# Kernel tuning notes

Hardware: AMD Instinct MI355X
Metric: run time of the kernel (lower is better)

## Reference

```python
"""One layer of a chunk-causal hybrid streaming-encoder trunk.

Input  x: (BATCH, SEQ, D_MODEL) float32 frames.
Output y: (BATCH, SEQ, D_MODEL) after one hybrid layer and a final RMSNorm.

N_META learned meta tokens are prepended (their own leading chunk) and dropped at the end.
Layer = x + W_out( sigmoid(g_A) * P_A(RWKV7(u)) + sigmoid(g_B) * P_B(DSA(u)) ),  u = RMSNorm(x)
        x + ConvGLU-FFN(RMSNorm(x))
Both mixers read columns of one combined input projection of u.
"""
import jax, jax.numpy as jnp
from jax import lax
import numpy as np

D_MODEL = 4096
BATCH = 1
SEQ = 16384
DEPTH = 1

CHUNK = 64
N_META = 16
Q_BLOCK = 128
MAX_TOPK = 256
NORM_EPS = 1e-6

A_HEAD_DIM = 64
A_WIDTH = D_MODEL // 2
A_HEADS = A_WIDTH // A_HEAD_DIM
A_DECAY_LORA = 96
A_ICLR_LORA = 96
A_GATE_LORA = 256
A_GN_EPS = 64e-5
A_SIZES = (A_WIDTH, A_WIDTH, A_WIDTH, A_DECAY_LORA, A_ICLR_LORA, A_GATE_LORA)
A_COLS = sum(A_SIZES)

B_HEAD_DIM = 128
B_WIDTH = D_MODEL // 2
B_HEADS = B_WIDTH // B_HEAD_DIM
B_KV_RANK = 512
IDX_HEADS = 32
IDX_DIM = 64
IDX_EPS = 1e-6
B_SIZES = (B_WIDTH, B_KV_RANK, IDX_HEADS * IDX_DIM, IDX_DIM, IDX_HEADS)
B_COLS = sum(B_SIZES)
IN_COLS = A_COLS + B_COLS

D_FF = 11008
CONV_W = 3


def rmsnorm(x, w, eps=NORM_EPS):
    xf = x.astype(jnp.float32)
    y = xf * lax.rsqrt(jnp.mean(xf * xf, axis=-1, keepdims=True) + eps)
    return (y * w.astype(jnp.float32)).astype(x.dtype)


def layernorm(x, w, b, eps):
    xf = x.astype(jnp.float32)
    mu = jnp.mean(xf, axis=-1, keepdims=True)
    var = jnp.mean(jnp.square(xf - mu), axis=-1, keepdims=True)
    y = (xf - mu) * lax.rsqrt(var + eps)
    return (y * w.astype(jnp.float32) + b.astype(jnp.float32)).astype(x.dtype)


def split_cols(z, sizes):
    return jnp.split(z, [int(c) for c in np.cumsum(sizes)[:-1]], axis=-1)


def chunk_ids(n):
    p = jnp.arange(n)
    return jnp.where(p < N_META, 0, 1 + (p - N_META) // CHUNK)


def causal_dwconv(x, w, b):
    k_w = w.shape[0]
    L = x.shape[1]
    xp = jnp.pad(x, ((0, 0), (k_w - 1, 0), (0, 0)))
    return sum(xp[:, i:i + L] * w[i] for i in range(k_w)) + b


def rwkv7_mix(za, mu, w0, w2, a0, a2, g2, k_k, k_a, r_k, ln_w, ln_b):
    """RWKV-7 time mixing on its projection columns za: (B, L, A_COLS) -> (B, L, A_WIDTH)."""
    f32 = jnp.float32
    B, L, _ = za.shape
    prev = jnp.pad(za, ((0, 0), (1, 0), (0, 0)))[:, :-1]
    zs = za + (prev - za) * mu
    r, k, v, w_lo, a_lo, g_lo = split_cols(zs, A_SIZES)
    w = -jax.nn.softplus(-(w0 + jnp.tanh(w_lo) @ w2)) - 0.5
    decay = jnp.exp(-jnp.exp(w.astype(f32)))
    a = jax.nn.sigmoid(a0 + a_lo @ a2)
    g = jax.nn.sigmoid(g_lo) @ g2

    def heads(t):
        return t.reshape(B, L, A_HEADS, A_HEAD_DIM)

    kk = heads(k * k_k).astype(f32)
    kk = kk * lax.rsqrt(jnp.sum(kk * kk, axis=-1, keepdims=True) + 1e-12)
    k = k * (1.0 + (a - 1.0) * k_a)
    rh, kh, vh, ah = heads(r).astype(f32), heads(k).astype(f32), heads(v).astype(f32), heads(a).astype(f32)
    bb = kk * ah

    def step(S, inp):
        r_t, d_t, k_t, v_t, kk_t, b_t = inp
        S = (S * d_t[:, :, None, :]
             - jnp.einsum('bhvk,bhk->bhv', S, kk_t)[..., None] * b_t[:, :, None, :]
             + v_t[..., None] * k_t[:, :, None, :])
        return S, jnp.einsum('bhvk,bhk->bhv', S, r_t)

    xs = tuple(jnp.moveaxis(t, 1, 0) for t in (rh, heads(decay), kh, vh, kk, bb))
    S0 = jnp.zeros((B, A_HEADS, A_HEAD_DIM, A_HEAD_DIM), f32)
    _, y = lax.scan(step, S0, xs)
    y = jnp.moveaxis(y, 0, 1)
    mu_y = jnp.mean(y, axis=-1, keepdims=True)
    var_y = jnp.mean(jnp.square(y - mu_y), axis=-1, keepdims=True)
    y = ((y - mu_y) * lax.rsqrt(var_y + A_GN_EPS)).reshape(B, L, A_WIDTH)
    y = y * ln_w.astype(f32) + ln_b.astype(f32)
    bonus = jnp.sum(rh * kh * r_k.astype(f32), axis=-1, keepdims=True) * vh
    y = (y + bonus.reshape(B, L, A_WIDTH)) * g.astype(f32)
    return y.astype(za.dtype)


def dsa_mix(zb, kv_norm_w, w_uk, w_uv, idx_ln_w, idx_ln_b, topk):
    """DSA sparse attention on its projection columns zb: (B, L, B_COLS) -> (B, L, B_WIDTH)."""
    f32 = jnp.float32
    B, L, _ = zb.shape
    q, c_kv, q_idx, k_idx, w_idx = split_cols(zb, B_SIZES)
    c_kv = rmsnorm(c_kv, kv_norm_w)
    k_idx = layernorm(k_idx, idx_ln_w, idx_ln_b, IDX_EPS)
    w_idx = w_idx * (IDX_HEADS ** -0.5 * IDX_DIM ** -0.5)
    n_blk = -(-L // Q_BLOCK)
    Lp = n_blk * Q_BLOCK

    def blocks(t):
        pad = [(0, 0), (0, Lp - L)] + [(0, 0)] * (t.ndim - 2)
        t = jnp.pad(t, pad)
        return jnp.moveaxis(t.reshape((B, n_blk, Q_BLOCK) + t.shape[2:]), 1, 0)

    q_blk = blocks(q.reshape(B, L, B_HEADS, B_HEAD_DIM))
    qi_blk = blocks(q_idx.reshape(B, L, IDX_HEADS, IDX_DIM))
    wi_blk = blocks(w_idx)
    cid = chunk_ids(Lp)
    cid_q = cid.reshape(n_blk, Q_BLOCK)
    cid_k = cid[:L]
    scale = B_HEAD_DIM ** -0.5
    k_idx_f = k_idx.astype(f32)

    def one_block(args):
        qb, qib, wib, cq = args
        rel = jax.nn.relu(jnp.einsum('bqhd,bsd->bqhs', qib.astype(f32), k_idx_f))
        score = jnp.einsum('bqhs,bqh->bqs', rel, wib.astype(f32))
        admissible = cid_k[None, None, :] <= cq[None, :, None]
        score = jnp.where(admissible, score, -jnp.inf)
        sel_score, sel_idx = lax.top_k(score, topk)
        valid = sel_score > -jnp.inf
        c_sel = jax.vmap(lambda c, i: c[i])(c_kv, sel_idx)
        q_lat = jnp.einsum('bqhd,hrd->bqhr', qb, w_uk)
        logits = jnp.einsum('bqhr,bqkr->bqhk', q_lat, c_sel).astype(f32) * scale
        logits = jnp.where(valid[:, :, None, :], logits, -jnp.inf)
        p = jax.nn.softmax(logits, axis=-1).astype(c_sel.dtype)
        o_lat = jnp.einsum('bqhk,bqkr->bqhr', p, c_sel)
        return jnp.einsum('bqhr,hrd->bqhd', o_lat, w_uv)

    o = lax.map(one_block, (q_blk, qi_blk, wi_blk, cid_q))
    o = jnp.moveaxis(o, 0, 1).reshape(B, Lp, B_WIDTH)[:, :L]
    return o


def setup_inputs(seed: int = 0) -> dict:
    key = jax.random.key(seed)
    ks = iter(jax.random.split(key, 40))

    def nrm(shape, scale=1.0):
        return jax.random.normal(next(ks), shape, jnp.float32) * scale

    def gain(shape):
        return 1.0 + nrm(shape, 0.05)

    ramp = (jnp.arange(A_WIDTH, dtype=jnp.float32) / (A_WIDTH - 1)) ** 1.5
    conv_base = jnp.array([0.2, 0.3, 1.0], jnp.float32)[None, :, None]
    return {
        "x": nrm((BATCH, SEQ, D_MODEL)),
        "meta_tokens": nrm((N_META, D_MODEL)),
        "norm_mix_w": gain((DEPTH, D_MODEL)),
        "w_in": nrm((DEPTH, D_MODEL, IN_COLS), D_MODEL ** -0.5),
        "mu_shift": jax.random.uniform(next(ks), (DEPTH, A_COLS), jnp.float32),
        "rwkv_w0": -6.0 + 5.0 * ramp[None, :] + nrm((DEPTH, A_WIDTH), 0.1),
        "rwkv_w2": nrm((DEPTH, A_DECAY_LORA, A_WIDTH), 0.1 * A_DECAY_LORA ** -0.5),
        "rwkv_a0": nrm((DEPTH, A_WIDTH), 0.1),
        "rwkv_a2": nrm((DEPTH, A_ICLR_LORA, A_WIDTH), 0.1 * A_ICLR_LORA ** -0.5),
        "rwkv_g2": nrm((DEPTH, A_GATE_LORA, A_WIDTH), A_GATE_LORA ** -0.5),
        "rwkv_k_k": 0.85 + nrm((DEPTH, A_WIDTH), 0.05),
        "rwkv_k_a": 1.0 + nrm((DEPTH, A_WIDTH), 0.05),
        "rwkv_r_k": nrm((DEPTH, A_HEADS, A_HEAD_DIM), 0.1),
        "rwkv_ln_w": gain((DEPTH, A_WIDTH)),
        "rwkv_ln_b": nrm((DEPTH, A_WIDTH), 0.02),
        "kv_norm_w": gain((DEPTH, B_KV_RANK)),
        "w_uk": nrm((DEPTH, B_HEADS, B_KV_RANK, B_HEAD_DIM), B_KV_RANK ** -0.5),
        "w_uv": nrm((DEPTH, B_HEADS, B_KV_RANK, B_HEAD_DIM), B_KV_RANK ** -0.5),
        "idx_ln_w": gain((DEPTH, IDX_DIM)),
        "idx_ln_b": nrm((DEPTH, IDX_DIM), 0.02),
        "w_proj_a": nrm((DEPTH, A_WIDTH, D_MODEL), A_WIDTH ** -0.5),
        "w_proj_b": nrm((DEPTH, B_WIDTH, D_MODEL), B_WIDTH ** -0.5),
        "w_gate": nrm((DEPTH, D_MODEL, 2 * D_MODEL), D_MODEL ** -0.5),
        "w_out": nrm((DEPTH, D_MODEL, D_MODEL), D_MODEL ** -0.5),
        "norm_ffn_w": gain((DEPTH, D_MODEL)),
        "w_ffn_in": nrm((DEPTH, D_MODEL, 2 * D_FF), D_MODEL ** -0.5),
        "ffn_conv_w": conv_base + nrm((DEPTH, CONV_W, 2 * D_FF), 0.1),
        "ffn_conv_b": nrm((DEPTH, 2 * D_FF), 0.02),
        "w_ffn_out": nrm((DEPTH, D_FF, D_MODEL), D_FF ** -0.5),
        "norm_final_w": gain((D_MODEL,)),
    }


def reference(x, meta_tokens, norm_mix_w, w_in, mu_shift, rwkv_w0, rwkv_w2, rwkv_a0, rwkv_a2,
              rwkv_g2, rwkv_k_k, rwkv_k_a, rwkv_r_k, rwkv_ln_w, rwkv_ln_b, kv_norm_w, w_uk, w_uv,
              idx_ln_w, idx_ln_b, w_proj_a, w_proj_b, w_gate, w_out, norm_ffn_w, w_ffn_in,
              ffn_conv_w, ffn_conv_b, w_ffn_out, norm_final_w):
    B = x.shape[0]
    topk = min(MAX_TOPK, SEQ // 4)
    meta = jnp.broadcast_to(meta_tokens[None].astype(x.dtype), (B, N_META, D_MODEL))
    h = jnp.concatenate([meta, x], axis=1)
    for l in range(DEPTH):
        u = rmsnorm(h, norm_mix_w[l])
        z = u @ w_in[l]
        za, zb = z[..., :A_COLS], z[..., A_COLS:]
        ya = rwkv7_mix(za, mu_shift[l], rwkv_w0[l], rwkv_w2[l], rwkv_a0[l], rwkv_a2[l], rwkv_g2[l],
                       rwkv_k_k[l], rwkv_k_a[l], rwkv_r_k[l], rwkv_ln_w[l], rwkv_ln_b[l])
        yb = dsa_mix(zb, kv_norm_w[l], w_uk[l], w_uv[l], idx_ln_w[l], idx_ln_b[l], topk)
        gates = jax.nn.sigmoid(u @ w_gate[l])
        g_a, g_b = gates[..., :D_MODEL], gates[..., D_MODEL:]
        merged = g_a * (ya @ w_proj_a[l]) + g_b * (yb @ w_proj_b[l])
        h = h + merged @ w_out[l]
        u = rmsnorm(h, norm_ffn_w[l])
        zf = causal_dwconv(u @ w_ffn_in[l], ffn_conv_w[l], ffn_conv_b[l])
        zg, zu = zf[..., :D_FF], zf[..., D_FF:]
        h = h + (jax.nn.silu(zg) * zu) @ w_ffn_out[l]
    y = rmsnorm(h, norm_final_w)
    return y[:, N_META:]
```

## Files before the change

### kernel.hip

```cpp
#include <hip/hip_runtime.h>
#include <cstdio>
#include <cstdint>
#define MK_ONE_LAUNCH 1
namespace pg8 {
#define PG8_LAS __attribute__((address_space(3)))
typedef unsigned short bf16_t;
typedef short bf16x8 __attribute__((ext_vector_type(8)));
typedef float f32x4 __attribute__((ext_vector_type(4)));
typedef unsigned u32x4 __attribute__((ext_vector_type(4)));
constexpr int BM = 256, BK = 64, HALF = 128, HTB = HALF * BK * 2  , STAGE_BYTES = 8 * HTB, NXCD = 8, WGM = 8;

__host__ __device__ __forceinline__ int lds_byte(int r, int c) { const int st = (r >> 4) * 2 + (c >> 5), rr = r & 15, cc = c & 31, ob = rr * 64 + cc * 2; return st * 1024 + (ob ^ (((ob >> 9) & 1) << 5)); }
__host__ __device__ __forceinline__ void stage_rc(int b, int& R, int& C) { const int st = b / 1024, sb = b % 1024, swz = sb ^ (((sb >> 9) & 1) << 5); R = (st >> 1) * 16 + swz / 64; C = (st & 1) * 32 + (swz % 64) / 2; }
__host__ __device__ __forceinline__ int perm32(int rho) { const int n = rho >> 4, i = rho & 15; return 8 * (i >> 2) + 4 * n + (i & 3); }

struct Unit { int pm, pn; };
struct Gemm { const bf16_t* A; const bf16_t* Bt; int M, N, K; };

struct StaticOrder {
    int nM, nN, nwg, G, c;
    __host__ __device__ void init(int M, int N, int G_, int c_) { nM = M / BM; nN = N / BM; nwg = nM * nN; G = G_; c = c_; }
    __host__ __device__ bool next(int i, Unit& u) const {
        const long L = (long)i * G + c; if (L >= nwg) return false;
        int wgid = (int)L; { const int q = nwg / NXCD, r = nwg % NXCD, xcd = wgid % NXCD, off = wgid / NXCD; wgid = (xcd < r ? xcd * (q + 1) : r * (q + 1) + (xcd - r) * q) + off; }
// ... 663 lines not shown
                    for (int e = 0; e < 4; ++e) o[e] = ((m0 + e == n ? 1.f : 0.f) - g[e]) * gc;
                    u32x2 w; w.x = cvtpk(o[0], o[1]); w.y = cvtpk(o[2], o[3]);
                    *(u32x2*)(GTP + it8 * 4096 + (size_t)n * 64 + 32 * (tm >> 1) + 8 * q + 4 * (tm & 1)) = w;
                    const f32x4 hh = (j ? h1 : h0) - (j ? u1 : u0);
                    const f32x4 gk = *(const LAS f32x4*)(gam + m0);
                    *(f32x4*)(HT + (it8 * 16 + tm * 4 + (tn0 + j)) * 256 + lane * 4) = hh * gk;
                }
            }
            f32x4 p0 = {0.f, 0.f, 0.f, 0.f}, p1 = p0, y0 = p0, y1 = p0, z0 = p0, z1 = p0;
            mm2(W_t, MRB, tm, tn0, r16, q, p0, p1);
            mm2(V_t, MRK, tm, tn0, r16, q, y0, y1);
            mm2(U0_t, MRB, tm, tn0, r16, q, z0, z1);
#pragma unroll
            for (int j = 0; j < 2; ++j) {
                const int t = (tn0 + j) * 16 + r16, tg = ch * 64 + t;
                const u32x2 o = *(const LAS u32x2*)(Rh_r + t * RS + m0); const f32x4 pm = j ? p1 : p0;
                u32x2 w; w.x = cvtpk(blo(o.x) - pm[0], bhi(o.x) - pm[1]); w.y = cvtpk(blo(o.y) - pm[2], bhi(o.y) - pm[3]);
                *(u32x2*)(PPo + (size_t)item * 4096 + t * 64 + m0) = w;
                if (tg < L) { const f32x4 yy = (j ? y1 : y0) - (j ? z1 : z0); u32x2 wy; wy.x = cvtpk(yy[0], yy[1]); wy.y = cvtpk(yy[2], yy[3]);
                    *(u32x2*)(Y0o + (size_t)tg * A_W + h * 64 + m0) = wy; }
            }
        }
    }
}

__device__ __forceinline__ void rb_chain(const P& p, int G) {
    const int tid = threadIdx.x, lane = tid & 63, wave = __builtin_amdgcn_readfirstlane(tid >> 6), r16 = lane & 15, q = lane >> 4;
    const int cw = blockIdx.x;
    if (cw < 128 && wave == 0) {
        const int h = cw >> 2, vg = cw & 3;
        const bf16_t* GTP = (const bf16_t*)((const unsigned char*)p.out + GTP_OFF); const float* HT = (const float*)((const unsigned char*)p.out + HT_OFF);
        bf16_t* ST = (bf16_t*)(p.ws + WS_ST);
        f32x4 acc[4];
#pragma unroll
        for (int i = 0; i < 4; ++i) acc[i] = (f32x4){0.f, 0.f, 0.f, 0.f};
        bf16x8_t ga[4][2]; f32x4 hv[4];
        {   const size_t it8 = (size_t)h;
#pragma unroll
            for (int i = 0; i < 4; ++i) { hv[i] = *(const f32x4*)(HT + (it8 * 16 + i * 4 + vg) * 256 + lane * 4);
#pragma unroll
                for (int s = 0; s < 2; ++s) ga[i][s] = *(const bf16x8_t*)(GTP + it8 * 4096 + (size_t)(i * 16 + r16) * 64 + s * 32 + q * 8); } }
#pragma unroll 1
        for (int c = 0; c < NCHUNK; ++c) {
            const size_t item = (size_t)c * 32 + h;
            bf16x8_t bfr[2];
            {   unsigned w[8];
#pragma unroll
                for (int i = 0; i < 4; ++i) { w[2 * i] = cvtpk(acc[i][0], acc[i][1]); w[2 * i + 1] = cvtpk(acc[i][2], acc[i][3]);
                    u32x2 o; o.x = w[2 * i]; o.y = w[2 * i + 1]; *(u32x2*)(ST + item * 4096 + (size_t)(vg * 16 + r16) * 64 + i * 16 + q * 4) = o; }
                u32x4 b0 = (u32x4){w[0], w[1], w[2], w[3]}, b1 = (u32x4){w[4], w[5], w[6], w[7]};
                bfr[0] = __builtin_bit_cast(bf16x8_t, b0); bfr[1] = __builtin_bit_cast(bf16x8_t, b1); }
            if (c == NCHUNK - 1) break;
            bf16x8_t gn[4][2]; f32x4 hn[4];
            if (c + 1 < 256) { const size_t it8 = (size_t)(c + 1) * 32 + h;
#pragma unroll
                for (int i = 0; i < 4; ++i) { hn[i] = *(const f32x4*)(HT + (it8 * 16 + i * 4 + vg) * 256 + lane * 4);
#pragma unroll
                    for (int s = 0; s < 2; ++s) gn[i][s] = *(const bf16x8_t*)(GTP + it8 * 4096 + (size_t)(i * 16 + r16) * 64 + s * 32 + q * 8); } }
            else {
#pragma unroll
                for (int i = 0; i < 4; ++i) { hn[i] = hv[i]; gn[i][0] = ga[i][0]; gn[i][1] = ga[i][1]; } }
#pragma unroll
            for (int i = 0; i < 4; ++i) { f32x4 a = hv[i];
                a = __builtin_amdgcn_mfma_f32_16x16x32_bf16(ga[i][0], bfr[0], a, 0, 0, 0);
                a = __builtin_amdgcn_mfma_f32_16x16x32_bf16(ga[i][1], bfr[1], a, 0, 0, 0);
                acc[i] = a; }
#pragma unroll
            for (int i = 0; i < 4; ++i) { hv[i] = hn[i]; ga[i][0] = gn[i][0]; ga[i][1] = gn[i][1]; }
        }
    }
}

__device__ __forceinline__ void rc_out(const P& p, int G) {
    const int tid = threadIdx.x, lane = tid & 63, wave = __builtin_amdgcn_readfirstlane(tid >> 6), r16 = lane & 15, q = lane >> 4;
    const bf16_t* Z = (const bf16_t*)(p.ws + WS_Z); const bf16_t* GGi = (const bf16_t*)(p.ws + WS_GG); const float* BS = (const float*)(p.ws + WS_BS);
    const bf16_t* ST = (const bf16_t*)(p.ws + WS_ST); const bf16_t* PPi = (const bf16_t*)(p.ws + WS_YB); bf16_t* YA = (bf16_t*)(p.ws + WS_YA);
    for (size_t i = (size_t)blockIdx.x * NT + tid; i < (size_t)(MP - L) * A_W / 8; i += (size_t)G * NT) *(u32x4*)(YA + (size_t)L * A_W + i * 8) = (u32x4){0u, 0u, 0u, 0u};
    const int tt = wave & 3;
    for (int item = blockIdx.x * 2 + (wave >> 2); item < NITEM; item += 2 * G) {
        const int ch = item >> 5, h = item & 31;
        const int t = tt * 16 + r16, tg = ch * 64 + t;
        f32x4 acc[4];
#pragma unroll
        for (int i = 0; i < 4; ++i) acc[i] = (f32x4){0.f, 0.f, 0.f, 0.f};
        const bf16_t* sp = ST + (size_t)item * 4096; const bf16_t* pp = PPi + (size_t)item * 4096 + (size_t)t * 64;
#pragma unroll
        for (int s = 0; s < 2; ++s) {
            const bf16x8_t b = *(const bf16x8_t*)(pp + s * 32 + q * 8);
#pragma unroll
            for (int i = 0; i < 4; ++i) { const bf16x8_t a = *(const bf16x8_t*)(sp + (size_t)(i * 16 + r16) * 64 + s * 32 + q * 8);
                acc[i] = __builtin_amdgcn_mfma_f32_16x16x32_bf16(a, b, acc[i], 0, 0, 0); }
        }
        if (tg < L) {
            float s1 = 0.f;
#pragma unroll
            for (int i = 0; i < 4; ++i) { const u32x2 y0 = *(const u32x2*)(YA + (size_t)tg * A_W + h * 64 + i * 16 + q * 4);
                acc[i][0] += blo(y0.x); acc[i][1] += bhi(y0.x); acc[i][2] += blo(y0.y); acc[i][3] += bhi(y0.y);
                s1 += (acc[i][0] + acc[i][1]) + (acc[i][2] + acc[i][3]); }
            s1 += __shfl_xor(s1, 16); s1 += __shfl_xor(s1, 32);
            const float mean = s1 * (1.f / 64.f);
            float s2 = 0.f;
#pragma unroll
            for (int i = 0; i < 4; ++i)
#pragma unroll
                for (int e = 0; e < 4; ++e) { const float d = acc[i][e] - mean; s2 += d * d; }
            s2 += __shfl_xor(s2, 16); s2 += __shfl_xor(s2, 32);
            const float rstd = rsqrtf(s2 * (1.f / 64.f) + 64e-5f);
            const float bs = BS[(size_t)tg * 32 + h];
#pragma unroll
            for (int i = 0; i < 4; ++i) {
                const int c = h * 64 + i * 16 + q * 4;
                const u32x2 zv = *(const u32x2*)(Z + (size_t)tg * NZ + 4096 + c);
                u32x2 pv = (u32x2){0u, 0u}; if (tg > 0) pv = *(const u32x2*)(Z + (size_t)(tg - 1) * NZ + 4096 + c);
                const u32x2 gg = *(const u32x2*)(GGi + (size_t)tg * A_W + c);
                const f32x4 lw = *(const f32x4*)(p.in[I_LNW] + c), lb = *(const f32x4*)(p.in[I_LNB] + c), mv = *(const f32x4*)(p.in[I_MU] + 4096 + c);
                const float zz[4] = {blo(zv.x), bhi(zv.x), blo(zv.y), bhi(zv.y)}, pz[4] = {blo(pv.x), bhi(pv.x), blo(pv.y), bhi(pv.y)}, gv[4] = {blo(gg.x), bhi(gg.x), blo(gg.y), bhi(gg.y)};
                float o[4];
#pragma unroll
                for (int e = 0; e < 4; ++e) { const float vv = zz[e] + (pz[e] - zz[e]) * mv[e]; const float yn = (acc[i][e] - mean) * rstd * lw[e] + lb[e]; o[e] = (yn + bs * vv) * gv[e]; }
                u32x2 w; w.x = cvtpk(o[0], o[1]); w.y = cvtpk(o[2], o[3]);
                *(u32x2*)(YA + (size_t)tg * A_W + c) = w;
            }
        }
    }
}

__device__ __forceinline__ void p4_dsa_prep(const P& p, int G) {
    const int tid = threadIdx.x, lane = tid & 63, wave = tid >> 6;
    const bf16_t* Z = (const bf16_t*)(p.ws + WS_Z);
    bf16_t* CKV = (bf16_t*)(p.ws + WS_CKV); float* KIDX = (float*)(p.ws + WS_KIDX);
    for (int t = blockIdx.x * NWAVES + wave; t < L; t += G * NWAVES) {
        const u32x4 raw = *(const u32x4*)(Z + (size_t)t * NZ + ZCKV + lane * 8);
        float x[8] = {blo(raw.x), bhi(raw.x), blo(raw.y), bhi(raw.y), blo(raw.z), bhi(raw.z), blo(raw.w), bhi(raw.w)};
        float s = 0.f;
#pragma unroll
        for (int e = 0; e < 8; ++e) s += x[e] * x[e];
        const float r = rsqrtf(wave_sum(s) * (1.f / KVR) + 1e-6f);
        const f32x4 w0 = *(const f32x4*)(p.in[I_KVNW] + lane * 8), w1 = *(const f32x4*)(p.in[I_KVNW] + lane * 8 + 4);
        u32x4 o; o.x = pk2(x[0] * r * w0.x, x[1] * r * w0.y); o.y = pk2(x[2] * r * w0.z, x[3] * r * w0.w); o.z = pk2(x[4] * r * w1.x, x[5] * r * w1.y); o.w = pk2(x[6] * r * w1.z, x[7] * r * w1.w);
        *(u32x4*)(CKV + (size_t)t * KVR + lane * 8) = o;
        const float ki = bf2f(Z[(size_t)t * NZ + ZKI + lane]);
        const float mean = wave_sum(ki) * (1.f / 64.f), dk = ki - mean, var = wave_sum(dk * dk) * (1.f / 64.f);
        const float kn_ = dk * rsqrtf(var + 1e-6f) * p.in[I_ILNW][lane] + p.in[I_ILNB][lane];
        KIDX[(size_t)t * IDXD + lane] = kn_;
        ((bf16_t*)(p.ws + WS_KIDXB))[(size_t)t * IDXD + lane] = f2bf(kn_);
    }
}

__device__ __forceinline__ unsigned fkey(float f) { const unsigned u = __float_as_uint(f); return (u & 0x80000000u) ? ~u : (u | 0x80000000u); }

typedef float f32x16 __attribute__((ext_vector_type(16)));
constexpr int SCR_N = 16416;
__device__ __forceinline__ unsigned lds_add(LAS unsigned* p, unsigned v) { return __hip_atomic_fetch_add(p, v, __ATOMIC_RELAXED, __HIP_MEMORY_SCOPE_WORKGROUP); }
__device__ __forceinline__ unsigned find_bin(LAS unsigned* hist, int nbins_per_thread, unsigned target, LAS unsigned* wtot, LAS unsigned* res, int tid, int lane, int wave) {
    unsigned loc[8]; unsigned s = 0;
#pragma unroll
    for (int j = 0; j < 8; ++j) { loc[j] = j < nbins_per_thread ? hist[tid * nbins_per_thread + j] : 0u; s += loc[j]; }
    unsigned v = s;
#pragma unroll
    for (int d = 1; d < 64; d <<= 1) { const unsigned o = (unsigned)__shfl_down((int)v, d); if (lane + d < 64) v += o; }
    if (lane == 0) wtot[wave] = v;
    __syncthreads();
    unsigned above = v - s;
#pragma unroll
    for (int w = 0; w < 8; ++w) if (w > wave) above += wtot[w];
    if (above < target && above + s >= target) {
        unsigned a = above;
#pragma unroll
        for (int j = 7; j >= 0; --j) if (j < nbins_per_thread) { if (a < target && a + loc[j] >= target) { res[0] = (unsigned)(tid * nbins_per_thread + j); res[1] = a; } a += loc[j]; }
    }
    __syncthreads();
    return 0u;
}
__device__ __forceinline__ void d2_topk(const P& p, LAS unsigned char* lds, int G) {
    const int tid = threadIdx.x, lane = tid & 63, wave = __builtin_amdgcn_readfirstlane(tid >> 6);
    const bf16_t* Z = (const bf16_t*)(p.ws + WS_Z); const bf16_t* KB = (const bf16_t*)(p.ws + WS_KIDXB); int* SEL = (int*)(p.ws + WS_SEL);
    float* scr = (float*)(p.ws + WS_R1) + (size_t)blockIdx.x * 2 * SCR_N;
    LAS unsigned* hist1 = (LAS unsigned*)lds;
    LAS unsigned* hist2 = (LAS unsigned*)(lds + 32768);
    LAS unsigned* misc = (LAS unsigned*)(lds + 32768 + 8192);
    const int key_l = lane & 31, hh = lane >> 5;
    for (int pr = blockIdx.x; pr < L / 2; pr += G) {
        const int tA = 2 * pr;
        const int n = tA < NMETA ? NMETA : NMETA + 64 * (1 + (tA - NMETA) / 64);
        if (n <= TOPK) {
            for (int i = tid; i < 2 * TOPK; i += NT) SEL[(size_t)tA * TOPK + i] = (i & 255) < n ? (i & 255) : -1;
            continue;
        }
        __syncthreads();
        for (int i = tid; i < 8192; i += NT) hist1[i] = 0u;
        bf16x8_t af[2][4]; float wv[2][16];
#pragma unroll
        for (int qq = 0; qq < 2; ++qq) {
            const bf16_t* zr = Z + (size_t)(tA + qq) * NZ;
#pragma unroll
            for (int ks = 0; ks < 4; ++ks) af[qq][ks] = *(const bf16x8_t*)(zr + ZQI + key_l * 64 + ks * 16 + hh * 8);
#pragma unroll
            for (int g = 0; g < 4; ++g) { const u32x2 w2 = *(const u32x2*)(zr + ZWI + 8 * g + 4 * hh);
                wv[qq][g * 4 + 0] = blo(w2.x) * 0.02209708691207961f; wv[qq][g * 4 + 1] = bhi(w2.x) * 0.02209708691207961f;
                wv[qq][g * 4 + 2] = blo(w2.y) * 0.02209708691207961f; wv[qq][g * 4 + 3] = bhi(w2.y) * 0.02209708691207961f; }
        }
        __syncthreads();
        const int ntile = (n + 31) / 32;
        for (int tile = wave; tile < ntile; tile += NWAVES) {
            const int s0 = tile * 32; int krow = s0 + key_l; if (krow >= n) krow = n - 1;
            bf16x8_t bfr[4];
#pragma unroll
            for (int ks = 0; ks < 4; ++ks) bfr[ks] = *(const bf16x8_t*)(KB + (size_t)krow * IDXD + ks * 16 + hh * 8);
            float part[2];
#pragma unroll
            for (int qq = 0; qq < 2; ++qq) {
                f32x16 acc;
#pragma unroll
                for (int i = 0; i < 16; ++i) acc[i] = 0.f;
#pragma unroll
                for (int ks = 0; ks < 4; ++ks) acc = __builtin_amdgcn_mfma_f32_32x32x16_bf16(af[qq][ks], bfr[ks], acc, 0, 0, 0);
                float s = 0.f;
#pragma unroll
                for (int i = 0; i < 16; ++i) s += wv[qq][i] * fmaxf(acc[i], 0.f);
                part[qq] = s;
            }
            const float mine = hh ? part[1] : part[0], give = hh ? part[0] : part[1];
            const float score = mine + __shfl_xor(give, 32);
            const int key = s0 + key_l;
            if (key < n) { scr[hh * SCR_N + key] = score; lds_add(hist1 + hh * 4096 + (fkey(score) >> 20), 1u); }
        }
        __syncthreads();
        unsigned b1[2], ab1[2], b2[2], ab2[2], b3[2], ab3[2];
#pragma unroll
        for (int qq = 0; qq < 2; ++qq) { find_bin(hist1 + qq * 4096, 8, TOPK, misc, misc + 16 + 2 * qq, tid, lane, wave); b1[qq] = misc[16 + 2 * qq]; ab1[qq] = misc[17 + 2 * qq]; }
        for (int i = tid; i < 2048; i += NT) hist2[i] = 0u;
        __syncthreads();
        for (int s = tid; s < n; s += NT) {
#pragma unroll
            for (int qq = 0; qq < 2; ++qq) { const unsigned k = fkey(scr[qq * SCR_N + s]); if ((k >> 20) == b1[qq]) lds_add(hist2 + qq * 1024 + ((k >> 10) & 1023u), 1u); }
        }
        __syncthreads();
#pragma unroll
        for (int qq = 0; qq < 2; ++qq) { find_bin(hist2 + qq * 1024, 2, TOPK - ab1[qq], misc, misc + 16 + 2 * qq, tid, lane, wave); b2[qq] = misc[16 + 2 * qq]; ab2[qq] = misc[17 + 2 * qq]; }
        for (int i = tid; i < 2048; i += NT) hist2[i] = 0u;
        __syncthreads();
        for (int s = tid; s < n; s += NT) {
#pragma unroll
            for (int qq = 0; qq < 2; ++qq) { const unsigned k = fkey(scr[qq * SCR_N + s]); if ((k >> 10) == ((b1[qq] << 10) | b2[qq])) lds_add(hist2 + qq * 1024 + (k & 1023u), 1u); }
        }
        __syncthreads();
#pragma unroll
        for (int qq = 0; qq < 2; ++qq) { find_bin(hist2 + qq * 1024, 2, TOPK - ab1[qq] - ab2[qq], misc, misc + 16 + 2 * qq, tid, lane, wave); b3[qq] = misc[16 + 2 * qq]; ab3[qq] = misc[17 + 2 * qq]; }
        if (tid < 4) misc[32 + tid] = 0u;
        __syncthreads();
        for (int s = tid; s < n; s += NT) {
#pragma unroll
            for (int qq = 0; qq < 2; ++qq) {
                const unsigned T = (b1[qq] << 20) | (b2[qq] << 10) | b3[qq]; const unsigned need = (unsigned)TOPK - ab1[qq] - ab2[qq] - ab3[qq];
                const unsigned k = fkey(scr[qq * SCR_N + s]);
                bool take = k > T;
                if (k == T) take = lds_add(misc + 34 + qq, 1u) < need;
                if (take) { const unsigned pos = lds_add(misc + 32 + qq, 1u); if (pos < (unsigned)TOPK) SEL[(size_t)(tA + qq) * TOPK + pos] = s; }
            }
        }
    }
}

__device__ __forceinline__ void d3_qlat(const P& p, int G) {
    const int tid = threadIdx.x, lane = tid & 63, wave = __builtin_amdgcn_readfirstlane(tid >> 6), r16 = lane & 15, q = lane >> 4;
    const bf16_t* Z = (const bf16_t*)(p.ws + WS_Z); const bf16_t* WK = (const bf16_t*)(p.ws + WS_WUKB); bf16_t* QL = (bf16_t*)(p.ws + WS_QLAT);
    for (int item = blockIdx.x * NWAVES + wave; item < (L / 16) * NH_B; item += G * NWAVES) {
        const int qb = item >> 4, h = item & 15, t0 = qb * 16;
        bf16x8_t bq[4];
#pragma unroll
        for (int ks = 0; ks < 4; ++ks) bq[ks] = *(const bf16x8_t*)(Z + (size_t)(t0 + r16) * NZ + ZQ + h * 128 + ks * 32 + q * 8);
        const bf16_t* wk = WK + (size_t)h * KVR * HD_B;
        for (int mt = 0; mt < 32; ++mt) {
            f32x4 acc = {0.f, 0.f, 0.f, 0.f};
#pragma unroll
            for (int ks = 0; ks < 4; ++ks) { const bf16x8_t a = *(const bf16x8_t*)(wk + (size_t)(mt * 16 + r16) * HD_B + ks * 32 + q * 8);
                acc = __builtin_amdgcn_mfma_f32_16x16x32_bf16(a, bq[ks], acc, 0, 0, 0); }
            u32x2 w; w.x = cvtpk(acc[0], acc[1]); w.y = cvtpk(acc[2], acc[3]);
            *(u32x2*)(QL + (size_t)(t0 + r16) * 8192 + h * 512 + mt * 16 + q * 4) = w;
        }
    }
}
__device__ __forceinline__ void d5_oproj(const P& p, int G) {
    const int tid = threadIdx.x, lane = tid & 63, wave = __builtin_amdgcn_readfirstlane(tid >> 6), r16 = lane & 15, q = lane >> 4;
    const bf16_t* OL = (const bf16_t*)(p.ws + WS_QLAT); const bf16_t* WV = (const bf16_t*)(p.ws + WS_WUVT); bf16_t* YB = (bf16_t*)(p.ws + WS_YB);
    for (size_t i = (size_t)blockIdx.x * NT + tid; i < (size_t)(MP - L) * A_W / 8; i += (size_t)G * NT) *(u32x4*)(YB + (size_t)L * A_W + i * 8) = (u32x4){0u, 0u, 0u, 0u};
    for (int item = blockIdx.x * NWAVES + wave; item < (L / 16) * NH_B; item += G * NWAVES) {
        const int qb = item >> 4, h = item & 15, t0 = qb * 16;
        f32x4 acc[8];
#pragma unroll
        for (int mt = 0; mt < 8; ++mt) acc[mt] = (f32x4){0.f, 0.f, 0.f, 0.f};
        const bf16_t* wv = WV + (size_t)h * HD_B * KVR; const bf16_t* ol = OL + (size_t)(t0 + r16) * 8192 + h * 512;
#pragma unroll 4
        for (int ks = 0; ks < 16; ++ks) {
            const bf16x8_t b = *(const bf16x8_t*)(ol + ks * 32 + q * 8);
#pragma unroll
            for (int mt = 0; mt < 8; ++mt) { const bf16x8_t a = *(const bf16x8_t*)(wv + (size_t)(mt * 16 + r16) * KVR + ks * 32 + q * 8);
                acc[mt] = __builtin_amdgcn_mfma_f32_16x16x32_bf16(a, b, acc[mt], 0, 0, 0); }
        }
#pragma unroll
        for (int mt = 0; mt < 8; ++mt) { u32x2 w; w.x = cvtpk(acc[mt][0], acc[mt][1]); w.y = cvtpk(acc[mt][2], acc[mt][3]);
            *(u32x2*)(YB + (size_t)(t0 + r16) * A_W + h * HD_B + mt * 16 + q * 4) = w; }
    }
}

constexpr int QLS = 520, PLS = 264, CTS = 520;
__device__ __forceinline__ void d4_attn(const P& p, LAS unsigned char* lds, int G) {
    const int tid = threadIdx.x, lane = tid & 63, wave = __builtin_amdgcn_readfirstlane(tid >> 6), r16 = lane & 15, q = lane >> 4;
    bf16_t* QO = (bf16_t*)(p.ws + WS_QLAT); const bf16_t* CKV = (const bf16_t*)(p.ws + WS_CKV); const int* SEL = (const int*)(p.ws + WS_SEL);
    LAS bf16_t* ql = (LAS bf16_t*)lds;
    LAS float* lg = (LAS float*)(lds + 16640);
    LAS bf16_t* pl = (LAS bf16_t*)(lds + 33024);
    LAS int* sl = (LAS int*)(lds + 41472);
    LAS bf16_t* ct = (LAS bf16_t*)(lds + 42496);
    const float scale = 0.08838834764831845f;
    for (int t = blockIdx.x; t < L; t += G) {
        __syncthreads();
        for (int i = tid; i < 1024; i += NT) { const int hd = i >> 6, c = i & 63; *(LAS u32x4*)(ql + hd * QLS + c * 8) = *(const u32x4*)(QO + (size_t)t * 8192 + hd * 512 + c * 8); }
        if (tid < TOPK) sl[tid] = SEL[(size_t)t * TOPK + tid];
        __syncthreads();
        {
            const int i0 = sl[wave * 32 + r16], i1 = sl[wave * 32 + 16 + r16];
            const bf16_t* row0 = CKV + (size_t)(i0 < 0 ? 0 : i0) * KVR; const bf16_t* row1 = CKV + (size_t)(i1 < 0 ? 0 : i1) * KVR;
            f32x4 c0 = {0.f, 0.f, 0.f, 0.f}, c1 = c0;
#pragma unroll 4
            for (int ks = 0; ks < 16; ++ks) {
                const bf16x8_t a = *(const LAS bf16x8_t*)(ql + r16 * QLS + ks * 32 + q * 8);
                const bf16x8_t b0 = *(const bf16x8_t*)(row0 + ks * 32 + q * 8), b1 = *(const bf16x8_t*)(row1 + ks * 32 + q * 8);
                c0 = __builtin_amdgcn_mfma_f32_16x16x32_bf16(a, b0, c0, 0, 0, 0); c1 = __builtin_amdgcn_mfma_f32_16x16x32_bf16(a, b1, c1, 0, 0, 0);
            }
#pragma unroll
            for (int e = 0; e < 4; ++e) { lg[(4 * q + e) * 256 + wave * 32 + r16] = i0 < 0 ? -INFINITY : c0[e] * scale; lg[(4 * q + e) * 256 + wave * 32 + 16 + r16] = i1 < 0 ? -INFINITY : c1[e] * scale; }
        }
        __syncthreads();
        for (int hd = wave * 2; hd < wave * 2 + 2; ++hd) {
            float v[4]; float mx = -INFINITY;
#pragma unroll
            for (int k = 0; k < 4; ++k) { v[k] = lg[hd * 256 + k * 64 + lane]; mx = fmaxf(mx, v[k]); }
            mx = wave_max(mx);
            float s = 0.f;
#pragma unroll
            for (int k = 0; k < 4; ++k) { v[k] = __expf(v[k] - mx); s += v[k]; }
            s = 1.f / wave_sum(s);
#pragma unroll
            for (int k = 0; k < 4; ++k) pl[hd * PLS + k * 64 + lane] = f2bf(v[k] * s);
        }
        f32x4 acc[4];
#pragma unroll
        for (int m = 0; m < 4; ++m) acc[m] = (f32x4){0.f, 0.f, 0.f, 0.f};
        for (int kt = 0; kt < 4; ++kt) {
            u32x4 st[8];
#pragma unroll
            for (int i = 0; i < 8; ++i) { const int idx = sl[kt * 64 + wave + 8 * i]; st[i] = *(const u32x4*)(CKV + (size_t)(idx < 0 ? 0 : idx) * KVR + lane * 8); }
            __syncthreads();
#pragma unroll
            for (int i = 0; i < 8; ++i) *(LAS u32x4*)(ct + (wave + 8 * i) * CTS + lane * 8) = st[i];
            __syncthreads();
#pragma unroll
            for (int ks = 0; ks < 2; ++ks) {
                const bf16x8_t b = *(const LAS bf16x8_t*)(pl + r16 * PLS + kt * 64 + ks * 32 + q * 8);
#pragma unroll
                for (int m = 0; m < 4; ++m) {
                    const LAS bf16_t* cp = ct + (ks * 32 + q * 8) * CTS + wave * 64 + m * 16 + r16;
                    bf16x8_t a;
#pragma unroll
                    for (int j = 0; j < 8; ++j) a[j] = (short)cp[j * CTS];
                    acc[m] = __builtin_amdgcn_mfma_f32_16x16x32_bf16(a, b, acc[m], 0, 0, 0);
                }
            }
        }
#pragma unroll
        for (int m = 0; m < 4; ++m) { u32x2 w; w.x = cvtpk(acc[m][0], acc[m][1]); w.y = cvtpk(acc[m][2], acc[m][3]);
            *(u32x2*)(QO + (size_t)t * 8192 + r16 * 512 + wave * 64 + m * 16 + q * 4) = w; }
    }
}

__device__ __forceinline__ void p12_norm_u2(const P& p, int G) {
    const int tid = threadIdx.x, lane = tid & 63, wave = tid >> 6;
    bf16_t* U = (bf16_t*)(p.ws + WS_U); const float* hmeta = (const float*)(p.ws + WS_HMETA);
    for (int m = blockIdx.x * NWAVES + wave; m < MP; m += G * NWAVES) {
        const float* src = m < NMETA ? hmeta + (size_t)m * D : (m < L ? p.out + (size_t)(m - NMETA) * D : nullptr);
        rms_row_bf16(src, p.in[I_NFW], U + (size_t)m * D, lane, 1e-6f);
    }
}
__device__ __forceinline__ void p18_final_norm(const P& p, int G) {
    const int tid = threadIdx.x, lane = tid & 63, wave = tid >> 6;
    const float* w = p.in[I_NFIN];
    for (int m = blockIdx.x * NWAVES + wave; m < SEQ; m += G * NWAVES) {
        float* row = p.out + (size_t)m * D;
        f32x4 v[16]; float s = 0.f;
#pragma unroll
        for (int j = 0; j < 16; ++j) { v[j] = *(const f32x4*)(row + (j * 64 + lane) * 4); s += (v[j].x * v[j].x + v[j].y * v[j].y) + (v[j].z * v[j].z + v[j].w * v[j].w); }
        const float r = rsqrtf(wave_sum(s) * (1.f / D) + 1e-6f);
#pragma unroll
        for (int j = 0; j < 16; ++j) { const f32x4 g = *(const f32x4*)(w + (j * 64 + lane) * 4); *(f32x4*)(row + (j * 64 + lane) * 4) = v[j] * r * g; }
    }
}

__device__ __forceinline__ void p14_conv_act(const P& p, int G, int pass) {
    const int tid = threadIdx.x;
    const bf16_t* ZF = (const bf16_t*)(p.ws + WS_ZF); bf16_t* ACT = (bf16_t*)(p.ws + WS_ACT);
    const float* cw = p.in[I_CW]; const float* cb = p.in[I_CB];
    const size_t nitems = (size_t)MP * 43 * 16;
    for (size_t it = (size_t)blockIdx.x * NT + tid; it < nitems; it += (size_t)G * NT) {
        const int g8 = (int)(it % 16), tl = (int)((it / 16) % 43), t = (int)(it / (16 * 43));
        const int ch = (pass * 43 + tl) * 128 + g8 * 8;
        u32x4 o = (u32x4){0u, 0u, 0u, 0u};
        if (t < L) {
            float zg[8], zu[8];
#pragma unroll
            for (int e = 0; e < 8; ++e) { zg[e] = cb[ch + e]; zu[e] = cb[DFF + ch + e]; }
#pragma unroll
// ... 133 lines not shown
```

Baseline: 14.44 ms.

## Restructure DSA top-k so each wave owns a query pair with LDS-staged keys

The indexer top-k stage now gives each wave its own query pair, and the 8 waves of a block share the same causal key range. Index keys are staged into LDS in double-buffered 256-row blocks with a register prefetch. Radix selection moves from block-wide passes with many __syncthreads to per-wave histograms of 10/11/11 bits, using wave-level find and ballot-based compaction. Work items are ordered to balance the triangular causal cost across blocks. This cuts global key reloads and block barriers, but needs more LDS and per-wave scratch and relies on a specific grid size for its balancing.

```diff
diff --git a/kernel.hip b/kernel.hip
--- a/kernel.hip
+++ b/kernel.hip
@@ -839,43 +839,40 @@
 typedef float f32x16 __attribute__((ext_vector_type(16)));
 constexpr int SCR_N = 16416;
 __device__ __forceinline__ unsigned lds_add(LAS unsigned* p, unsigned v) { return __hip_atomic_fetch_add(p, v, __ATOMIC_RELAXED, __HIP_MEMORY_SCOPE_WORKGROUP); }
-__device__ __forceinline__ unsigned find_bin(LAS unsigned* hist, int nbins_per_thread, unsigned target, LAS unsigned* wtot, LAS unsigned* res, int tid, int lane, int wave) {
-    unsigned loc[8]; unsigned s = 0;
-#pragma unroll
-    for (int j = 0; j < 8; ++j) { loc[j] = j < nbins_per_thread ? hist[tid * nbins_per_thread + j] : 0u; s += loc[j]; }
+constexpr int KST = 72;
+template <int NBL> __device__ __forceinline__ void wfind(const LAS unsigned* hist, unsigned target, int lane, unsigned& b, unsigned& ab) {
+    unsigned loc[NBL]; unsigned s = 0;
+#pragma unroll
+    for (int j = 0; j < NBL; j += 4) { const u32x4 v4 = *(const LAS u32x4*)(hist + lane * NBL + j); loc[j] = v4.x; loc[j + 1] = v4.y; loc[j + 2] = v4.z; loc[j + 3] = v4.w; s += (v4.x + v4.y) + (v4.z + v4.w); }
     unsigned v = s;
 #pragma unroll
     for (int d = 1; d < 64; d <<= 1) { const unsigned o = (unsigned)__shfl_down((int)v, d); if (lane + d < 64) v += o; }
-    if (lane == 0) wtot[wave] = v;
-    __syncthreads();
-    unsigned above = v - s;
-#pragma unroll
-    for (int w = 0; w < 8; ++w) if (w > wave) above += wtot[w];
-    if (above < target && above + s >= target) {
-        unsigned a = above;
-#pragma unroll
-        for (int j = 7; j >= 0; --j) if (j < nbins_per_thread) { if (a < target && a + loc[j] >= target) { res[0] = (unsigned)(tid * nbins_per_thread + j); res[1] = a; } a += loc[j]; }
-    }
-    __syncthreads();
-    return 0u;
+    const unsigned above = v - s;
+    const bool found = above < target && above + s >= target;
+    unsigned bb = 0u, aa = 0u;
+    if (found) { unsigned a = above;
+#pragma unroll
+        for (int j = NBL - 1; j >= 0; --j) { if (a < target && a + loc[j] >= target) { bb = (unsigned)(lane * NBL + j); aa = a; } a += loc[j]; } }
+    const unsigned long long m = __ballot(found);
+    const int src = m ? (int)__builtin_ctzll(m) : 0;
+    b = (unsigned)__shfl((int)bb, src); ab = (unsigned)__shfl((int)aa, src);
 }
 __device__ __forceinline__ void d2_topk(const P& p, LAS unsigned char* lds, int G) {
     const int tid = threadIdx.x, lane = tid & 63, wave = __builtin_amdgcn_readfirstlane(tid >> 6);
     const bf16_t* Z = (const bf16_t*)(p.ws + WS_Z); const bf16_t* KB = (const bf16_t*)(p.ws + WS_KIDXB); int* SEL = (int*)(p.ws + WS_SEL);
-    float* scr = (float*)(p.ws + WS_R1) + (size_t)blockIdx.x * 2 * SCR_N;
-    LAS unsigned* hist1 = (LAS unsigned*)lds;
-    LAS unsigned* hist2 = (LAS unsigned*)(lds + 32768);
-    LAS unsigned* misc = (LAS unsigned*)(lds + 32768 + 8192);
+    float* scr = (float*)(p.ws + WS_R1) + ((size_t)blockIdx.x * NWAVES + wave) * 2 * SCR_N;
+    LAS bf16_t* ksb = (LAS bf16_t*)lds;
+    LAS unsigned* hw = (LAS unsigned*)(lds + 73728) + wave * 2048;
     const int key_l = lane & 31, hh = lane >> 5;
-    for (int pr = blockIdx.x; pr < L / 2; pr += G) {
-        const int tA = 2 * pr;
-        const int n = tA < NMETA ? NMETA : NMETA + 64 * (1 + (tA - NMETA) / 64);
-        if (n <= TOPK) {
-            for (int i = tid; i < 2 * TOPK; i += NT) SEL[(size_t)tA * TOPK + i] = (i & 255) < n ? (i & 255) : -1;
-            continue;
-        }
-        __syncthreads();
-        for (int i = tid; i < 8192; i += NT) hist1[i] = 0u;
+    for (int t = blockIdx.x; t < NMETA + 192; t += G) { const int n = t < NMETA ? NMETA : NMETA + 64 * (1 + (t - NMETA) / 64);
+        if (tid < TOPK) SEL[(size_t)t * TOPK + tid] = tid < n ? tid : -1; }
+    const int nui = (G == 256) ? 4 : (1012 + G - 1) / G;
+    for (int ui = 0; ui < nui; ++ui) {
+        int i = (int)blockIdx.x + ui * G;
+        if (G == 256) i = ui == 0 ? (int)blockIdx.x : (ui == 1 ? 511 - (int)blockIdx.x : (ui == 2 ? 512 + (int)blockIdx.x : 1023 - (int)blockIdx.x));
+        if (i >= 1012) continue;
+        const int c = 256 - (i >> 2), r = i & 3, n = NMETA + 64 * c;
+        const int tA = NMETA + 64 * (c - 1) + 16 * r + 2 * wave;
         bf16x8_t af[2][4]; float wv[2][16];
 #pragma unroll
         for (int qq = 0; qq < 2; ++qq) {
@@ -887,64 +884,87 @@
                 wv[qq][g * 4 + 0] = blo(w2.x) * 0.02209708691207961f; wv[qq][g * 4 + 1] = bhi(w2.x) * 0.02209708691207961f;
                 wv[qq][g * 4 + 2] = blo(w2.y) * 0.02209708691207961f; wv[qq][g * 4 + 3] = bhi(w2.y) * 0.02209708691207961f; }
         }
+#pragma unroll
+        for (int j = 0; j < 8; ++j) *(LAS u32x4*)(hw + (j * 64 + lane) * 4) = (u32x4){0u, 0u, 0u, 0u};
+        const int nblk = (n + 255) >> 8;
         __syncthreads();
-        const int ntile = (n + 31) / 32;
-        for (int tile = wave; tile < ntile; tile += NWAVES) {
-            const int s0 = tile * 32; int krow = s0 + key_l; if (krow >= n) krow = n - 1;
-            bf16x8_t bfr[4];
-#pragma unroll
-            for (int ks = 0; ks < 4; ++ks) bfr[ks] = *(const bf16x8_t*)(KB + (size_t)krow * IDXD + ks * 16 + hh * 8);
-            float part[2];
-#pragma unroll
-            for (int qq = 0; qq < 2; ++qq) {
-                f32x16 acc;
-#pragma unroll
-                for (int i = 0; i < 16; ++i) acc[i] = 0.f;
-#pragma unroll
-                for (int ks = 0; ks < 4; ++ks) acc = __builtin_amdgcn_mfma_f32_32x32x16_bf16(af[qq][ks], bfr[ks], acc, 0, 0, 0);
-                float s = 0.f;
-#pragma unroll
-                for (int i = 0; i < 16; ++i) s += wv[qq][i] * fmaxf(acc[i], 0.f);
-                part[qq] = s;
+        {
+            const int kk = tid >> 1, hf = tid & 1; const int src = kk < n ? kk : n - 1;
+            const u32x4* gp = (const u32x4*)(KB + (size_t)src * IDXD + hf * 32);
+#pragma unroll
+            for (int j = 0; j < 4; ++j) *(LAS u32x4*)(ksb + kk * KST + hf * 32 + j * 8) = gp[j];
+        }
+        __syncthreads();
+        for (int b = 0; b < nblk; ++b) {
+            u32x4 pre[4];
+            const bool more = b + 1 < nblk;
+            if (more) { const int kk = (b + 1) * 256 + (tid >> 1); const int src = kk < n ? kk : n - 1; const u32x4* gp = (const u32x4*)(KB + (size_t)src * IDXD + (tid & 1) * 32);
+#pragma unroll
+                for (int j = 0; j < 4; ++j) pre[j] = gp[j]; }
+            const LAS bf16_t* kb = ksb + (b & 1) * 256 * KST;
+#pragma unroll 2
+            for (int tt = 0; tt < 8; ++tt) {
+                const int s0 = b * 256 + tt * 32;
+                if (s0 < n) {
+                    bf16x8_t bfr[4];
+#pragma unroll
+                    for (int ks = 0; ks < 4; ++ks) bfr[ks] = *(const LAS bf16x8_t*)(kb + (tt * 32 + key_l) * KST + ks * 16 + hh * 8);
+                    float part[2];
+#pragma unroll
+                    for (int qq = 0; qq < 2; ++qq) {
+                        f32x16 acc;
+#pragma unroll
+                        for (int e = 0; e < 16; ++e) acc[e] = 0.f;
+#pragma unroll
+                        for (int ks = 0; ks < 4; ++ks) acc = __builtin_amdgcn_mfma_f32_32x32x16_bf16(af[qq][ks], bfr[ks], acc, 0, 0, 0);
+                        float s = 0.f;
+#pragma unroll
+                        for (int e = 0; e < 16; ++e) s += wv[qq][e] * fmaxf(acc[e], 0.f);
+                        part[qq] = s;
+                    }
+                    const float mine = hh ? part[1] : part[0], give = hh ? part[0] : part[1];
+                    const float score = mine + __shfl_xor(give, 32);
+                    const int key = s0 + key_l;
+                    if (key < n) { scr[hh * SCR_N + key] = score; lds_add(hw + hh * 1024 + (fkey(score) >> 22), 1u); }
+                }
             }
-            const float mine = hh ? part[1] : part[0], give = hh ? part[0] : part[1];
-            const float score = mine + __shfl_xor(give, 32);
-            const int key = s0 + key_l;
-            if (key < n) { scr[hh * SCR_N + key] = score; lds_add(hist1 + hh * 4096 + (fkey(score) >> 20), 1u); }
-        }
-        __syncthreads();
-        unsigned b1[2], ab1[2], b2[2], ab2[2], b3[2], ab3[2];
-#pragma unroll
-        for (int qq = 0; qq < 2; ++qq) { find_bin(hist1 + qq * 4096, 8, TOPK, misc, misc + 16 + 2 * qq, tid, lane, wave); b1[qq] = misc[16 + 2 * qq]; ab1[qq] = misc[17 + 2 * qq]; }
-        for (int i = tid; i < 2048; i += NT) hist2[i] = 0u;
-        __syncthreads();
-        for (int s = tid; s < n; s += NT) {
-#pragma unroll
-            for (int qq = 0; qq < 2; ++qq) { const unsigned k = fkey(scr[qq * SCR_N + s]); if ((k >> 20) == b1[qq]) lds_add(hist2 + qq * 1024 + ((k >> 10) & 1023u), 1u); }
-        }
-        __syncthreads();
-#pragma unroll
-        for (int qq = 0; qq < 2; ++qq) { find_bin(hist2 + qq * 1024, 2, TOPK - ab1[qq], misc, misc + 16 + 2 * qq, tid, lane, wave); b2[qq] = misc[16 + 2 * qq]; ab2[qq] = misc[17 + 2 * qq]; }
-        for (int i = tid; i < 2048; i += NT) hist2[i] = 0u;
-        __syncthreads();
-        for (int s = tid; s < n; s += NT) {
-#pragma unroll
-            for (int qq = 0; qq < 2; ++qq) { const unsigned k = fkey(scr[qq * SCR_N + s]); if ((k >> 10) == ((b1[qq] << 10) | b2[qq])) lds_add(hist2 + qq * 1024 + (k & 1023u), 1u); }
-        }
-        __syncthreads();
-#pragma unroll
-        for (int qq = 0; qq < 2; ++qq) { find_bin(hist2 + qq * 1024, 2, TOPK - ab1[qq] - ab2[qq], misc, misc + 16 + 2 * qq, tid, lane, wave); b3[qq] = misc[16 + 2 * qq]; ab3[qq] = misc[17 + 2 * qq]; }
-        if (tid < 4) misc[32 + tid] = 0u;
-        __syncthreads();
-        for (int s = tid; s < n; s += NT) {
-#pragma unroll
-            for (int qq = 0; qq < 2; ++qq) {
-                const unsigned T = (b1[qq] << 20) | (b2[qq] << 10) | b3[qq]; const unsigned need = (unsigned)TOPK - ab1[qq] - ab2[qq] - ab3[qq];
-                const unsigned k = fkey(scr[qq * SCR_N + s]);
-                bool take = k > T;
-                if (k == T) take = lds_add(misc + 34 + qq, 1u) < need;
-                if (take) { const unsigned pos = lds_add(misc + 32 + qq, 1u); if (pos < (unsigned)TOPK) SEL[(size_t)(tA + qq) * TOPK + pos] = s; }
-            }
+            if (more) { const int kk = tid >> 1, hf = tid & 1;
+#pragma unroll
+                for (int j = 0; j < 4; ++j) *(LAS u32x4*)(ksb + ((b + 1) & 1) * 256 * KST + kk * KST + hf * 32 + j * 8) = pre[j]; }
+            __syncthreads();
+        }
+        unsigned b1[2], ab1[2];
+        wfind<16>(hw, TOPK, lane, b1[0], ab1[0]); wfind<16>(hw + 1024, TOPK, lane, b1[1], ab1[1]);
+        const int nv4 = (n + 3) >> 2;
+#pragma unroll 1
+        for (int qq = 0; qq < 2; ++qq) {
+            const float* sq = scr + qq * SCR_N;
+#pragma unroll
+            for (int j = 0; j < 8; ++j) *(LAS u32x4*)(hw + (j * 64 + lane) * 4) = (u32x4){0u, 0u, 0u, 0u};
+            for (int s4 = lane; s4 < nv4; s4 += 64) { const f32x4 v = *(const f32x4*)(sq + s4 * 4);
+#pragma unroll
+                for (int e = 0; e < 4; ++e) { const unsigned k = fkey(v[e]); if ((k >> 22) == b1[qq]) lds_add(hw + ((k >> 11) & 2047u), 1u); } }
+            unsigned b2, ab2; wfind<32>(hw, TOPK - ab1[qq], lane, b2, ab2);
+#pragma unroll
+            for (int j = 0; j < 8; ++j) *(LAS u32x4*)(hw + (j * 64 + lane) * 4) = (u32x4){0u, 0u, 0u, 0u};
+            const unsigned pfx = (b1[qq] << 11) | b2;
+            for (int s4 = lane; s4 < nv4; s4 += 64) { const f32x4 v = *(const f32x4*)(sq + s4 * 4);
+#pragma unroll
+                for (int e = 0; e < 4; ++e) { const unsigned k = fkey(v[e]); if ((k >> 11) == pfx) lds_add(hw + (k & 2047u), 1u); } }
+            unsigned b3, ab3; wfind<32>(hw, TOPK - ab1[qq] - ab2, lane, b3, ab3);
+            const unsigned T = (pfx << 11) | b3; const unsigned need = (unsigned)TOPK - ab1[qq] - ab2 - ab3;
+            unsigned cnt = 0u, cntT = 0u; int* sel = SEL + (size_t)(tA + qq) * TOPK;
+            const unsigned long long lt = (1ull << lane) - 1ull;
+            for (int s4b = 0; s4b < nv4; s4b += 64) { const int s4 = s4b + lane; f32x4 v = {0.f, 0.f, 0.f, 0.f}; const bool inr = s4 < nv4; if (inr) v = *(const f32x4*)(sq + s4 * 4);
+#pragma unroll
+                for (int e = 0; e < 4; ++e) { const unsigned k = fkey(v[e]); const bool gt = inr && k > T, eq = inr && k == T;
+                    const unsigned long long mg = __ballot(gt), me = __ballot(eq);
+                    const unsigned rk_e = cntT + (unsigned)__builtin_popcountll(me & lt);
+                    const bool take_e = eq && rk_e < need;
+                    const unsigned long long mt = __ballot(take_e);
+                    const unsigned long long mall = mg | mt;
+                    if (gt || take_e) { const unsigned pos = cnt + (unsigned)__builtin_popcountll(mall & lt); if (pos < (unsigned)TOPK) sel[pos] = s4 * 4 + e; }
+                    cnt += (unsigned)__builtin_popcountll(mall); cntT += (unsigned)__builtin_popcountll(me); } }
         }
     }
 }
```

Result: faster. 13.26 ms, median of 2 (-8.2%).
